# Optimization experiments

Hardware: AMD Instinct MI355X
Metric: run time of the kernel (lower is better)

Reference implementation:

```python
"""Hybrid streaming-encoder trunk (chunk-causal, CHUNK = 64 frames).

Each of DEPTH layers computes
  h   = RMSNorm(x)
  one combined input projection of h, with its columns partitioned into
      FoX q/k/v/forget-gate | MLA q-latent, kv-latent, rotary key | retention q/k/v/gate | 3 branch gates
  A   = forgetting attention (FoX): softmax(q.k/sqrt(d) + c_t - c_s), c = cumsum(log sigmoid(forget logits)), s <= t
  B   = multi-head latent attention (DeepSeek-V3): low-rank q and kv latents, decoupled shared rotary key, chunk-causal mask
  C   = multi-scale retention (RetNet), chunkwise-recurrent form, rotary q/k, per-head RMS norm, swish output gate
  m   = sum_i sigmoid(gate_i(h)) * (branch_i @ W_branch_i)        (per-channel gated merge, each term D_MODEL wide)
  x   = x + m @ W_out
  x   = x + ConvFFN(RMSNorm(x)):  (gelu(causal_dwconv3(h W_up)) * (h W_gate)) W_down
followed by a final RMSNorm.

Inputs : x (BATCH, SEQ, D_MODEL) float32; per-layer parameters stacked on a leading DEPTH axis.
Output : (BATCH, SEQ, D_MODEL).
"""
import jax
import jax.numpy as jnp
from jax import lax
import numpy as np

D_MODEL = 2048
BATCH = 8
SEQ = 4096
DEPTH = 4

CHUNK = 64
Q_BLOCK = 128
NORM_EPS = 1e-6
ROPE_THETA = 10000.0

FOX_HEADS = 6
FOX_DH = 128
FOX_W = FOX_HEADS * FOX_DH
FORGET_BIAS_CENTER = 3.0

MLA_HEADS = 6
MLA_NOPE = 128
MLA_ROPE = 64
MLA_V = 128
MLA_Q_LORA = 512
MLA_KV_LORA = 256
MLA_W = MLA_HEADS * MLA_V

RET_HEADS = 4
RET_DK = 128
RET_DV = 256
RET_QK_W = RET_HEADS * RET_DK
RET_V_W = RET_HEADS * RET_DV

N_BRANCH = 3

D_FF = 5632
CONV_W = 3

IN_SPLITS = (FOX_W, FOX_W, FOX_W, FOX_HEADS,
             MLA_Q_LORA, MLA_KV_LORA, MLA_ROPE,
             RET_QK_W, RET_QK_W, RET_V_W, RET_V_W,
             N_BRANCH * D_MODEL)
IN_WIDTH = sum(IN_SPLITS)


def rms_norm(x, g):
    xf = x.astype(jnp.float32)
    y = xf * lax.rsqrt(jnp.mean(xf * xf, axis=-1, keepdims=True) + NORM_EPS)
    return (y * g.astype(jnp.float32)).astype(x.dtype)


def apply_rope(x):
    s, d = x.shape[1], x.shape[-1]
    pos = jnp.arange(s, dtype=jnp.float32)
    inv_freq = ROPE_THETA ** (-jnp.arange(0, d, 2, dtype=jnp.float32) / d)
    ang = pos[:, None] * inv_freq[None, :]
    cos = jnp.cos(ang)[None, :, None, :]
    sin = jnp.sin(ang)[None, :, None, :]
    xf = x.astype(jnp.float32)
    x1, x2 = xf[..., : d // 2], xf[..., d // 2:]
    return jnp.concatenate([x1 * cos - x2 * sin, x2 * cos + x1 * sin], axis=-1).astype(x.dtype)


def block_attention(q, k, v, scale, frame_causal, log_decay_cum):
    '''Softmax attention swept over 128-query blocks.
    q, k: (B, H, S, dq); v: (B, H, S, dv); log_decay_cum: (B, H, S) float32 or None.
    frame_causal: key s visible iff s <= t; otherwise chunk-causal (chunk(s) <= chunk(t)).
    Each query block only reads keys up to its (chunk-aligned) end.'''
    s_len = q.shape[2]
    outs = []
    for s0 in range(0, s_len, Q_BLOCK):
        s1 = s0 + Q_BLOCK
        logits = jnp.einsum('bhqd,bhkd->bhqk', q[:, :, s0:s1], k[:, :, :s1]).astype(jnp.float32) * scale
        if log_decay_cum is not None:
            logits = logits + log_decay_cum[:, :, s0:s1, None] - log_decay_cum[:, :, None, :s1]
        q_pos = jnp.arange(s0, s1)
        k_pos = jnp.arange(s1)
        if frame_causal:
            mask = k_pos[None, :] <= q_pos[:, None]
        else:
            mask = (k_pos // CHUNK)[None, :] <= (q_pos // CHUNK)[:, None]
        p = jax.nn.softmax(jnp.where(mask, logits, -jnp.inf), axis=-1).astype(v.dtype)
        outs.append(jnp.einsum('bhqk,bhkd->bhqd', p, v[:, :, :s1]))
    return jnp.concatenate(outs, axis=2)


def fox_mixer(q, k, v, f_logit, b_f):
    b, s = q.shape[:2]
    def heads(t):
        return t.reshape(b, s, FOX_HEADS, FOX_DH).transpose(0, 2, 1, 3)
    log_f = jax.nn.log_sigmoid(f_logit.astype(jnp.float32) + b_f.astype(jnp.float32))
    c = jnp.cumsum(log_f, axis=1).transpose(0, 2, 1)
    o = block_attention(heads(q), heads(k), heads(v), FOX_DH ** -0.5, True, c)
    return o.transpose(0, 2, 1, 3).reshape(b, s, FOX_W)


def mla_mixer(c_q, c_kv, k_rope, q_norm_g, kv_norm_g, w_uq, w_ukv):
    b, s = c_q.shape[:2]
    q = (rms_norm(c_q, q_norm_g) @ w_uq).reshape(b, s, MLA_HEADS, MLA_NOPE + MLA_ROPE)
    q = jnp.concatenate([q[..., :MLA_NOPE], apply_rope(q[..., MLA_NOPE:])], axis=-1)
    kv = (rms_norm(c_kv, kv_norm_g) @ w_ukv).reshape(b, s, MLA_HEADS, MLA_NOPE + MLA_V)
    k_nope, v = kv[..., :MLA_NOPE], kv[..., MLA_NOPE:]
    k_r = apply_rope(k_rope[:, :, None, :])
    k = jnp.concatenate([k_nope, jnp.broadcast_to(k_r, (b, s, MLA_HEADS, MLA_ROPE))], axis=-1)
    o = block_attention(q.transpose(0, 2, 1, 3), k.transpose(0, 2, 1, 3), v.transpose(0, 2, 1, 3),
                        (MLA_NOPE + MLA_ROPE) ** -0.5, False, None)
    return o.transpose(0, 2, 1, 3).reshape(b, s, MLA_W)


def retention_mixer(q, k, v, g):
    b, s = q.shape[:2]
    n = s // CHUNK
    dt = v.dtype
    q = apply_rope(q.reshape(b, s, RET_HEADS, RET_DK))
    k = apply_rope(k.reshape(b, s, RET_HEADS, RET_DK)) * (RET_DK ** -0.5)
    qc = q.reshape(b, n, CHUNK, RET_HEADS, RET_DK)
    kc = k.reshape(b, n, CHUNK, RET_HEADS, RET_DK)
    vc = v.reshape(b, n, CHUNK, RET_HEADS, RET_DV)
    log_gamma = jnp.log(1.0 - 2.0 ** (-5.0 - jnp.arange(RET_HEADS, dtype=jnp.float32)))
    idx = jnp.arange(CHUNK, dtype=jnp.float32)
    intra_decay = jnp.exp(log_gamma[:, None, None] * jnp.abs(idx[:, None] - idx[None, :]))
    state_in = jnp.exp(log_gamma[:, None] * (CHUNK - 1 - idx)[None, :])
    cross_decay = jnp.exp(log_gamma[:, None] * (idx + 1.0)[None, :])
    chunk_decay = jnp.exp(log_gamma * CHUNK)
    scores = jnp.einsum('bnjhd,bnlhd->bnhjl', qc, kc) * intra_decay.astype(dt)
    intra = jnp.einsum('bnhjl,bnlhe->bnjhe', scores, vc)
    kv_chunk = jnp.einsum('bnlhd,hl,bnlhe->nbhde', kc, state_in.astype(dt), vc).astype(jnp.float32)
    def step(state, kv_n):
        return chunk_decay[None, :, None, None] * state + kv_n, state
    _, prev = lax.scan(step, jnp.zeros((b, RET_HEADS, RET_DK, RET_DV), jnp.float32), kv_chunk)
    cross = jnp.einsum('bnjhd,nbhde->bnjhe', qc, prev.astype(dt)) * cross_decay.T[None, None, :, :, None].astype(dt)
    o = (intra + cross).reshape(b, s, RET_HEADS, RET_DV).astype(jnp.float32)
    o = o * lax.rsqrt(jnp.mean(o * o, axis=-1, keepdims=True) + NORM_EPS)
    return o.reshape(b, s, RET_V_W).astype(dt) * jax.nn.silu(g)


def conv_ffn(h, w_up, w_gate, conv_w, conv_b, w_down):
    s = h.shape[1]
    u = h @ w_up
    u_pad = jnp.pad(u, ((0, 0), (CONV_W - 1, 0), (0, 0)))
    u_conv = conv_b + sum(conv_w[i] * u_pad[:, i:i + s] for i in range(CONV_W))
    return (jax.nn.gelu(u_conv) * (h @ w_gate)) @ w_down


def _normal(key, shape, fan_in):
    return jax.random.normal(key, shape, jnp.float32) * (fan_in ** -0.5)


def _gain(key, shape):
    return 1.0 + 0.02 * jax.random.normal(key, shape, jnp.float32)


def setup_inputs(seed: int = 0) -> dict:
    key = jax.random.key(seed)
    ks = jax.random.split(key, 20)
    L, D = DEPTH, D_MODEL
    return {
        'x': jax.random.normal(ks[0], (BATCH, SEQ, D), jnp.float32),
        'norm1_g': _gain(ks[1], (L, D)),
        'w_in': _normal(ks[2], (L, D, IN_WIDTH), D),
        'mla_q_norm_g': _gain(ks[3], (L, MLA_Q_LORA)),
        'mla_kv_norm_g': _gain(ks[4], (L, MLA_KV_LORA)),
        'mla_w_uq': _normal(ks[5], (L, MLA_Q_LORA, MLA_HEADS * (MLA_NOPE + MLA_ROPE)), MLA_Q_LORA),
        'mla_w_ukv': _normal(ks[6], (L, MLA_KV_LORA, MLA_HEADS * (MLA_NOPE + MLA_V)), MLA_KV_LORA),
        'fox_b_f': FORGET_BIAS_CENTER + 0.1 * jax.random.normal(ks[7], (L, FOX_HEADS), jnp.float32),
        'w_br_fox': _normal(ks[8], (L, FOX_W, D), FOX_W),
        'w_br_mla': _normal(ks[9], (L, MLA_W, D), MLA_W),
        'w_br_ret': _normal(ks[10], (L, RET_V_W, D), RET_V_W),
        'w_out': _normal(ks[11], (L, D, D), D),
        'norm2_g': _gain(ks[12], (L, D)),
        'ffn_w_up': _normal(ks[13], (L, D, D_FF), D),
        'ffn_w_gate': _normal(ks[14], (L, D, D_FF), D),
        'ffn_conv_w': _normal(ks[15], (L, CONV_W, D_FF), CONV_W),
        'ffn_conv_b': 0.02 * jax.random.normal(ks[16], (L, D_FF), jnp.float32),
        'ffn_w_down': _normal(ks[17], (L, D_FF, D), D_FF),
        'final_norm_g': _gain(ks[18], (D,)),
    }


def reference(x, norm1_g, w_in, mla_q_norm_g, mla_kv_norm_g, mla_w_uq, mla_w_ukv, fox_b_f,
              w_br_fox, w_br_mla, w_br_ret, w_out, norm2_g, ffn_w_up, ffn_w_gate,
              ffn_conv_w, ffn_conv_b, ffn_w_down, final_norm_g):
    b, s, d = x.shape
    split_points = [int(p) for p in np.cumsum(IN_SPLITS)[:-1]]
    for i in range(DEPTH):
        h = rms_norm(x, norm1_g[i])
        (fq, fk, fv, ff, mq, mkv, mkr, rq, rk, rv, rg, gates) = jnp.split(h @ w_in[i], split_points, axis=-1)
        a = fox_mixer(fq, fk, fv, ff, fox_b_f[i])
        bm = mla_mixer(mq, mkv, mkr, mla_q_norm_g[i], mla_kv_norm_g[i], mla_w_uq[i], mla_w_ukv[i])
        c = retention_mixer(rq, rk, rv, rg)
        g = jax.nn.sigmoid(gates.astype(jnp.float32)).astype(x.dtype).reshape(b, s, N_BRANCH, d)
        merged = (g[:, :, 0] * (a @ w_br_fox[i])
                  + g[:, :, 1] * (bm @ w_br_mla[i])
                  + g[:, :, 2] * (c @ w_br_ret[i]))
        x = x + merged @ w_out[i]
        x = x + conv_ffn(rms_norm(x, norm2_g[i]), ffn_w_up[i], ffn_w_gate[i],
                         ffn_conv_w[i], ffn_conv_b[i], ffn_w_down[i])
    return rms_norm(x, final_norm_g)
```

## Files before the change

kernel.hip:

```cpp
#include <hip/hip_runtime.h>
#include <cstdio>
#include <cstdint>
#include <cmath>
#ifndef MK_PER_PHASE
#define MK_PER_PHASE 0
#endif
#include <cstring>
namespace pg8 {
#define PG8_LAS __attribute__((address_space(3)))
typedef unsigned short bf16_t;
typedef short bf16x8 __attribute__((ext_vector_type(8)));
typedef float f32x4 __attribute__((ext_vector_type(4)));
typedef unsigned u32x4 __attribute__((ext_vector_type(4)));
constexpr int BM = 256, BK = 64, HALF = 128, HTB = HALF * BK * 2  , STAGE_BYTES = 8 * HTB, NXCD = 8, WGM = 8;

__host__ __device__ __forceinline__ int lds_byte(int r, int c) { const int st = (r >> 4) * 2 + (c >> 5), rr = r & 15, cc = c & 31, ob = rr * 64 + cc * 2; return st * 1024 + (ob ^ (((ob >> 9) & 1) << 5)); }
__host__ __device__ __forceinline__ void stage_rc(int b, int& R, int& C) { const int st = b / 1024, sb = b % 1024, swz = sb ^ (((sb >> 9) & 1) << 5); R = (st >> 1) * 16 + swz / 64; C = (st & 1) * 32 + (swz % 64) / 2; }
__host__ __device__ __forceinline__ int perm32(int rho) { const int n = rho >> 4, i = rho & 15; return 8 * (i >> 2) + 4 * n + (i & 3); }

struct Unit { int pm, pn; };
struct Gemm { const bf16_t* A; const bf16_t* Bt; int M, N, K; };

struct StaticOrder {
    int nM, nN, nwg, G, c;
// ... 229 lines not shown
            PG8_STAGE(PG8_SB(1, 1), b3 + hstepB, voffB);
            PG8_WAIT_V(6); PG8_BAR; PG8_MMA(1, 1, At, B1); PG8_BAR;
            }
        }
        if constexpr (ALIGN_EPI) { if (wr == 0) PG8_BAR; }
        if constexpr (!Epi::AFTER_DRAIN) { E(acc, cur, wr, wc, fr, fq); S.done(cur); }
        if (!has_next) break;
        if (nxt.sub == 0) {
#pragma unroll
        for (int a = 0; a < 2; ++a)
#pragma unroll
            for (int b = 0; b < 2; ++b)
#pragma unroll
                for (int m = 0; m < 4; ++m)
#pragma unroll
                    for (int n = 0; n < 2; ++n) acc[a][b][m][n] = (f32x4){0.f, 0.f, 0.f, 0.f}; }
        cur = nxt; cA = nA; cB = nB; ++ui; nt = g.nt(cur.sub);
        if constexpr (ALIGN_EPI) { if (wr == 1) PG8_BAR; }
    }
    PG8_WAIT_V(0);
    if constexpr (!ALIGN_EPI) { if (wr == 0) PG8_BAR; }
    PG8_BAR;
    if constexpr (Epi::AFTER_DRAIN) { E.fused(acc, cur, wr, wc, fr, fq, lds, wid, lane); S.done(cur); }
#undef PG8_SA
#undef PG8_SB
#undef PG8_STAGE
#undef PG8_LDA
#undef PG8_LDB
#undef PG8_MMA
#undef PG8_WAIT_V
#undef PG8_WAIT_L
#undef PG8_BAR
#undef PG8_SCHED
}
}

namespace pg8 {
typedef float f32x2 __attribute__((ext_vector_type(2)));
__device__ __forceinline__ unsigned cvt_pk_bf16(float lo, float hi) { unsigned r; asm volatile("v_cvt_pk_bf16_f32 %0, %1, %2" : "=v"(r) : "v"(lo), "v"(hi)); return r; }
__device__ __forceinline__ void store8(bf16_t* p, const f32x4 v0, const f32x4 v1) {
    u32x4 w; w.x = cvt_pk_bf16(v0[0], v0[1]); w.y = cvt_pk_bf16(v0[2], v0[3]); w.z = cvt_pk_bf16(v1[0], v1[1]); w.w = cvt_pk_bf16(v1[2], v1[3]); *(u32x4*)p = w; }
__device__ __forceinline__ float fsigmoid(float x) { return __builtin_amdgcn_rcpf(1.0f + __builtin_amdgcn_exp2f(-1.4426950408889634f * x)); }
__device__ __forceinline__ f32x4 act4(const f32x4 v, const int ACT) {
    if (ACT == 0) return v;
    f32x4 o;
#pragma unroll
    for (int j = 0; j < 4; ++j) { const float s = fsigmoid(v[j]); o[j] = (ACT == 1) ? v[j] * s : s; }
    return o; }
__device__ __forceinline__ void bf8_to_f32(const u32x4 w, f32x4& a, f32x4& b) {
    a[0] = __uint_as_float(w.x << 16); a[1] = __uint_as_float(w.x & 0xffff0000u); a[2] = __uint_as_float(w.y << 16); a[3] = __uint_as_float(w.y & 0xffff0000u);
    b[0] = __uint_as_float(w.z << 16); b[1] = __uint_as_float(w.z & 0xffff0000u); b[2] = __uint_as_float(w.w << 16); b[3] = __uint_as_float(w.w & 0xffff0000u); }

constexpr int SEQ_MASK = 4095;
__device__ __forceinline__ void rope4(const float* tab, const f32x4 a, const f32x4 b, float sc, bf16_t* p1, bf16_t* p2) {
    typedef unsigned u32x2 __attribute__((ext_vector_type(2)));
    const f32x4 t0 = *(const f32x4*)(tab), t1 = *(const f32x4*)(tab + 4);
    const float o10 = (a[0] * t0[0] - b[0] * t0[1]) * sc, o20 = (b[0] * t0[0] + a[0] * t0[1]) * sc;
    const float o11 = (a[1] * t0[2] - b[1] * t0[3]) * sc, o21 = (b[1] * t0[2] + a[1] * t0[3]) * sc;
    const float o12 = (a[2] * t1[0] - b[2] * t1[1]) * sc, o22 = (b[2] * t1[0] + a[2] * t1[1]) * sc;
    const float o13 = (a[3] * t1[2] - b[3] * t1[3]) * sc, o23 = (b[3] * t1[2] + a[3] * t1[3]) * sc;
    u32x2 w1, w2; w1.x = cvt_pk_bf16(o10, o11); w1.y = cvt_pk_bf16(o12, o13); w2.x = cvt_pk_bf16(o20, o21); w2.y = cvt_pk_bf16(o22, o23);
    *(u32x2*)p1 = w1; *(u32x2*)p2 = w2;
}
#define EPI_FENCE() asm volatile("" ::: "memory")

struct EpiInProj {
    static constexpr bool PERM = true, AFTER_DRAIN = false;
    unsigned char* ws; size_t o_fqkv, o_cq, o_ckv, o_kr, o_rq, o_rk, o_rv, o_rg, o_gates, o_ff, o_t128, o_t64; int skip;
    __device__ __forceinline__ void plain(const f32x4 (&acc)[2][2][4][2], bf16_t* dst, int ld, int colbase, int act, int row0, int wc, int fq) const {
        const int col0 = colbase + wc * 32 + 8 * fq;
#pragma unroll
        for (int ai = 0; ai < 2; ++ai)
#pragma unroll
            for (int m = 0; m < 4; ++m) { bf16_t* rowp = dst + (size_t)(row0 + ai * HALF + m * 16) * ld + col0;
#pragma unroll
                for (int bj = 0; bj < 2; ++bj) { f32x4 v0 = acc[ai][bj][m][0], v1 = acc[ai][bj][m][1];
                    if (act) {
#pragma unroll
                        for (int j = 0; j < 4; ++j) { const float s0 = fsigmoid(v0[j]), s1 = fsigmoid(v1[j]); v0[j] = (act == 1) ? v0[j] * s0 : s0; v1[j] = (act == 1) ? v1[j] * s1 : s1; } }
                    if (skip == 2) { u32x4 w; w.x = cvt_pk_bf16(v0[0], v0[1]); w.y = cvt_pk_bf16(v0[2], v0[3]); w.z = cvt_pk_bf16(v1[0], v1[1]); w.w = cvt_pk_bf16(v1[2], v1[3]); asm volatile("" :: "v"(w)); }
                    else store8(rowp + bj * HALF, v0, v1); }
                EPI_FENCE(); }
    }
    __device__ __forceinline__ void rope128(const f32x4 (&acc)[2][2][4][2], bf16_t* dst, int t, float sc, int row0, int wc, int fq) const {
        const int x = 32 * wc + 8 * fq, hh = x >> 6, i0 = x & 63, head = 2 * t + hh; const float* T128 = (const float*)(ws + o_t128);
#pragma unroll
        for (int ai = 0; ai < 2; ++ai)
#pragma unroll
            for (int m = 0; m < 4; ++m) { const int row = row0 + ai * HALF + m * 16, pos = row & SEQ_MASK;
                const float* tp = T128 + ((size_t)pos * 64 + i0) * 2; bf16_t* p = dst + (size_t)row * 512 + 128 * head + i0;
                rope4(tp, acc[ai][0][m][0], acc[ai][1][m][0], sc, p, p + 64); rope4(tp + 8, acc[ai][0][m][1], acc[ai][1][m][1], sc, p + 4, p + 68);
                EPI_FENCE(); }
    }
    __device__ __forceinline__ void misc(const f32x4 (&acc)[2][2][4][2], int row0, int wc, int fq) const {
        if (wc == 0) { const int i0 = 8 * fq; const float* T64 = (const float*)(ws + o_t64); bf16_t* kr = (bf16_t*)(ws + o_kr);
#pragma unroll
            for (int ai = 0; ai < 2; ++ai)
#pragma unroll
                for (int m = 0; m < 4; ++m) { const int row = row0 + ai * HALF + m * 16, pos = row & SEQ_MASK;
                    const float* tp = T64 + ((size_t)pos * 32 + i0) * 2; bf16_t* p = kr + (size_t)row * 64 + i0;
                    rope4(tp, acc[ai][0][m][0], acc[ai][1][m][0], 1.0f, p, p + 32); rope4(tp + 8, acc[ai][0][m][1], acc[ai][1][m][1], 1.0f, p + 4, p + 36);
                    EPI_FENCE(); }
        } else if (wc == 1) { if (fq == 0) { float* ff = (float*)(ws + o_ff);
#pragma unroll
            for (int ai = 0; ai < 2; ++ai)
#pragma unroll
                for (int m = 0; m < 4; ++m) { const int row = row0 + ai * HALF + m * 16; float* p = ff + (size_t)row * 8; *(f32x4*)p = acc[ai][0][m][0]; *(f32x4*)(p + 4) = acc[ai][0][m][1]; } } }
    }
    __device__ __forceinline__ void operator()(const f32x4 (&acc)[2][2][4][2], const Unit& u, int wr, int wc, int fr, int fq) const {
        const int pn = u.pn, row0 = u.pm * BM + wr * 64 + fr;
        if (skip == 1) {
#pragma unroll
            for (int ai = 0; ai < 2; ++ai)
#pragma unroll
                for (int bj = 0; bj < 2; ++bj)
#pragma unroll
                    for (int m = 0; m < 4; ++m) asm volatile("" :: "v"(acc[ai][bj][m][0]), "v"(acc[ai][bj][m][1]));
            return; }
        if (pn == 12) misc(acc, row0, wc, fq);
        else if (pn >= 13 && pn < 17) { const bool isk = pn >= 15; rope128(acc, (bf16_t*)(ws + (isk ? o_rk : o_rq)), isk ? pn - 15 : pn - 13, isk ? 0.08838834764831845f : 1.0f, row0, wc, fq); }
        else { size_t off; int ld, cb, act = 0;
            if (pn < 9) { off = o_fqkv; ld = 2304; cb = 256 * pn; }
            else if (pn < 11) { off = o_cq; ld = 512; cb = 256 * (pn - 9); }
            else if (pn == 11) { off = o_ckv; ld = 256; cb = 0; }
            else if (pn < 21) { off = o_rv; ld = 1024; cb = 256 * (pn - 17); }
            else if (pn < 25) { off = o_rg; ld = 1024; cb = 256 * (pn - 21); act = 1; }
            else { off = o_gates; ld = 6144; cb = 256 * (pn - 25); act = 2; }
            plain(acc, (bf16_t*)(ws + off), ld, cb, act, row0, wc, fq); }
    }
};

struct EpiUq {
    static constexpr bool PERM = true, AFTER_DRAIN = false;
    bf16_t* qm; const float* rstd; const float* T64;
    __device__ __forceinline__ void operator()(const f32x4 (&acc)[2][2][4][2], const Unit& u, int wr, int wc, int fr, int fq) const {
        const int pn = u.pn, row0 = u.pm * BM + wr * 64 + fr;
        float rsv[2][4];
#pragma unroll
        for (int ai = 0; ai < 2; ++ai)
#pragma unroll
            for (int m = 0; m < 4; ++m) rsv[ai][m] = rstd[row0 + ai * HALF + m * 16];
        if (pn < 3) {
#pragma unroll
            for (int ai = 0; ai < 2; ++ai)
#pragma unroll
                for (int m = 0; m < 4; ++m) { const int row = row0 + ai * HALF + m * 16; const float rs = rsv[ai][m];
#pragma unroll
                    for (int bj = 0; bj < 2; ++bj) store8(qm + (size_t)row * 1152 + 192 * (2 * pn + bj) + 32 * wc + 8 * fq, acc[ai][bj][m][0] * rs, acc[ai][bj][m][1] * rs);
                    EPI_FENCE(); }
        } else { const int head = (pn == 3) ? wc : 4 + wc; if (head < 6) { const int i0 = 8 * fq;
#pragma unroll
            for (int ai = 0; ai < 2; ++ai)
#pragma unroll
                for (int m = 0; m < 4; ++m) { const int row = row0 + ai * HALF + m * 16, pos = row & SEQ_MASK; const float rs = rsv[ai][m];
                    const float* tp = T64 + ((size_t)pos * 32 + i0) * 2; bf16_t* p = qm + (size_t)row * 1152 + 192 * head + 128 + i0;
                    rope4(tp, acc[ai][0][m][0], acc[ai][1][m][0], rs, p, p + 32); rope4(tp + 8, acc[ai][0][m][1], acc[ai][1][m][1], rs, p + 4, p + 36);
                    EPI_FENCE(); } } }
    }
};
struct EpiUkv {
    static constexpr bool PERM = true, AFTER_DRAIN = false;
    bf16_t* kvm; const float* rstd;
    __device__ __forceinline__ void operator()(const f32x4 (&acc)[2][2][4][2], const Unit& u, int wr, int wc, int fr, int fq) const {
        const int row0 = u.pm * BM + wr * 64 + fr, col0 = u.pn * BM + wc * 32 + 8 * fq;
        float rsv[2][4];
#pragma unroll
        for (int ai = 0; ai < 2; ++ai)
#pragma unroll
            for (int m = 0; m < 4; ++m) rsv[ai][m] = rstd[row0 + ai * HALF + m * 16];
#pragma unroll
        for (int ai = 0; ai < 2; ++ai)
#pragma unroll
            for (int m = 0; m < 4; ++m) { const int row = row0 + ai * HALF + m * 16; const float rs = rsv[ai][m];
#pragma unroll
                for (int bj = 0; bj < 2; ++bj) store8(kvm + (size_t)row * 1536 + col0 + bj * HALF, acc[ai][bj][m][0] * rs, acc[ai][bj][m][1] * rs);
                EPI_FENCE(); }
    }
};
template <int PASS> struct EpiMerge {
    static constexpr bool PERM = true, AFTER_DRAIN = false;
    const bf16_t* gates; float* tmp; bf16_t* out;
    __device__ __forceinline__ void operator()(const f32x4 (&acc)[2][2][4][2], const Unit& u, int wr, int wc, int fr, int fq) const {
        const int row0 = u.pm * BM + wr * 64 + fr, col0 = u.pn * BM + wc * 32 + 8 * fq;
#pragma unroll
        for (int ai = 0; ai < 2; ++ai)
#pragma unroll
            for (int m = 0; m < 4; ++m) { const int row = row0 + ai * HALF + m * 16;
#pragma unroll
                for (int bj = 0; bj < 2; ++bj) { const int col = col0 + bj * HALF;
                    f32x4 g0, g1; bf8_to_f32(*(const u32x4*)(gates + (size_t)row * 6144 + 2048 * PASS + col), g0, g1);
                    f32x4 v0 = g0 * acc[ai][bj][m][0], v1 = g1 * acc[ai][bj][m][1];
                    float* tp = tmp + (size_t)row * 2048 + col;
                    if (PASS > 0) { v0 += *(const f32x4*)tp; v1 += *(const f32x4*)(tp + 4); }
                    if (PASS < 2) { *(f32x4*)tp = v0; *(f32x4*)(tp + 4) = v1; }
                    else store8(out + (size_t)row * 2048 + col, v0, v1);
                    EPI_FENCE(); } }
    }
};
struct EpiMergeM {
    static constexpr bool PERM = true, AFTER_DRAIN = false;
    const bf16_t* gates; bf16_t* out;
    __device__ __forceinline__ void operator()(f32x4 (&acc)[2][2][4][2], const UnitM& u, int wr, int wc, int fr, int fq) const {
        int t_ = threadIdx.x; asm volatile("" : "+v"(t_)); (void)fr; (void)fq; const int lrow0 = wr * 64 + (t_ & 15), lcol0 = wc * 32 + 8 * ((t_ >> 4) & 3);
        const int sub = u.sub;
#pragma unroll
        for (int ai = 0; ai < 2; ++ai) {
            u32x4 ga[4][2], gb[4][2];
#pragma unroll
            for (int m = 0; m < 4; ++m)
#pragma unroll
                for (int bj = 0; bj < 2; ++bj) { const bf16_t* gp = gates + ((size_t)u.pm * BM + lrow0 + ai * HALF + m * 16) * 6144 + 2048 * sub + u.pn * BM + lcol0 + bj * HALF;
                    ga[m][bj] = *(const u32x4*)gp; if (sub < 2) gb[m][bj] = *(const u32x4*)(gp + 2048); }
#pragma unroll
            for (int m = 0; m < 4; ++m)
#pragma unroll
                for (int bj = 0; bj < 2; ++bj) { f32x4 a0, a1; bf8_to_f32(ga[m][bj], a0, a1);
#pragma unroll
                    for (int j = 0; j < 4; ++j) { a0[j] = fmaxf(a0[j], 1e-30f); a1[j] = fmaxf(a1[j], 1e-30f); }
                    if (sub < 2) { f32x4 b0, b1; bf8_to_f32(gb[m][bj], b0, b1);
#pragma unroll
                        for (int j = 0; j < 4; ++j) { a0[j] *= __builtin_amdgcn_rcpf(fmaxf(b0[j], 1e-30f)); a1[j] *= __builtin_amdgcn_rcpf(fmaxf(b1[j], 1e-30f)); }
                        acc[ai][bj][m][0] *= a0; acc[ai][bj][m][1] *= a1; }
                    else store8(out + ((size_t)u.pm * BM + lrow0 + ai * HALF + m * 16) * 2048 + u.pn * BM + lcol0 + bj * HALF, acc[ai][bj][m][0] * a0, acc[ai][bj][m][1] * a1); }
            EPI_FENCE(); }
    }
};
struct EpiResid {
    static constexpr bool PERM = true, AFTER_DRAIN = false;
    bf16_t* xb;
    __device__ __forceinline__ void operator()(const f32x4 (&acc)[2][2][4][2], const Unit& u, int wr, int wc, int fr, int fq) const {
        int t_ = threadIdx.x; asm volatile("" : "+v"(t_)); (void)fr; (void)fq;
        const int row0 = u.pm * BM + wr * 64 + (t_ & 15), col0 = u.pn * BM + wc * 32 + 8 * ((t_ >> 4) & 3);
#pragma unroll
        for (int ai = 0; ai < 2; ++ai) {
            u32x4 b[4][2];
#pragma unroll
            for (int m = 0; m < 4; ++m)
#pragma unroll
                for (int bj = 0; bj < 2; ++bj) b[m][bj] = *(const u32x4*)(xb + (size_t)(row0 + ai * HALF + m * 16) * 4096 + col0 + bj * HALF);
#pragma unroll
            for (int m = 0; m < 4; ++m)
#pragma unroll
                for (int bj = 0; bj < 2; ++bj) { f32x4 x0, x1; bf8_to_f32(b[m][bj], x0, x1);
                    store8(xb + (size_t)(row0 + ai * HALF + m * 16) * 4096 + col0 + bj * HALF, x0 + acc[ai][bj][m][0], x1 + acc[ai][bj][m][1]); }
            EPI_FENCE(); }
    }
};
__device__ __forceinline__ float gelu_gate(float xc, float g) {
    const float z = xc * __builtin_fmaf(0.044715f * xc, xc, 1.0f);
    return xc * __builtin_amdgcn_rcpf(1.0f + __builtin_amdgcn_exp2f(-2.3022081985378545f * z)) * g;
}
template <int CTRL> __device__ __forceinline__ float dpp_f(float old, float src) {
    return __builtin_bit_cast(float, __builtin_amdgcn_update_dpp(__builtin_bit_cast(int, old), __builtin_bit_cast(int, src), CTRL, 0xf, 0xf, false)); }
struct EpiConvAct {
    static constexpr bool PERM = true, AFTER_DRAIN = false;
    bf16_t* act; float* utail; float* uhead; float* ghead; const float* cw; const float* cb; PG8_LAS float* xbuf;
    __device__ __forceinline__ void operator()(const f32x4 (&acc)[2][2][4][2], const Unit& u, int wr_, int wc_, int fr_, int fq_) const {
        int t_ = threadIdx.x; asm volatile("" : "+v"(t_)); const int fr = t_ & 15, fq = (t_ >> 4) & 3, wr = wr_, wc = wc_; (void)fr_; (void)fq_;
        const int lc = 32 * wc + 8 * fq, f0 = u.pn * HALF + lc;
        if (fr >= 14) {
#pragma unroll
            for (int ai = 0; ai < 2; ++ai) { PG8_LAS float* xp = xbuf + ((2 * ai + wr) * 2 + (fr - 14)) * 128 + lc; *(PG8_LAS f32x4*)xp = acc[ai][0][3][0]; *(PG8_LAS f32x4*)(xp + 4) = acc[ai][0][3][1]; }
            if (wr == 1) { float* tp = utail + ((size_t)u.pm * 2 + (fr - 14)) * 5632 + f0; *(f32x4*)tp = acc[1][0][3][0]; *(f32x4*)(tp + 4) = acc[1][0][3][1]; } }
        if (fr < 2 && wr == 0) { const size_t o = ((size_t)u.pm * 2 + fr) * 5632 + f0;
            *(f32x4*)(uhead + o) = acc[0][0][0][0]; *(f32x4*)(uhead + o + 4) = acc[0][0][0][1]; *(f32x4*)(ghead + o) = acc[0][1][0][0]; *(f32x4*)(ghead + o + 4) = acc[0][1][0][1]; }
        asm volatile("s_waitcnt lgkmcnt(0)" ::: "memory"); __builtin_amdgcn_s_barrier(); asm volatile("" ::: "memory");
        float w0[8], w1[8], w2[8], bb[8];
#pragma unroll
        for (int h = 0; h < 2; ++h) { const f32x4 a = *(const f32x4*)(cw + f0 + 4 * h), b = *(const f32x4*)(cw + 5632 + f0 + 4 * h), c = *(const f32x4*)(cw + 2 * 5632 + f0 + 4 * h), d = *(const f32x4*)(cb + f0 + 4 * h);
// ... 84 lines not shown
    auto rx = __builtin_amdgcn_permlane32_swap(a.x, b.x, false, false); auto ry = __builtin_amdgcn_permlane32_swap(a.y, b.y, false, false);
    const u32x4 w = {rx[0], ry[0], rx[1], ry[1]}; *(u32x4*)row_pair_base = w; }
struct UnitPtrs {
    const bf16_t* Q; int ldq;
    const bf16_t* K; int ldk;
    const bf16_t* V; int ldv;
    const bf16_t* KR;
    const float* bias;
    const bf16_t* G;
    bf16_t* O; int ldo;
    int P0;
    float c2;
    const bf16_t* ST;
    int T0;
};
template <int MODE>
__device__ __forceinline__ void mixer_unit(const UnitPtrs& U, ATT_LAS char* lds, unsigned* qhead, volatile ATT_LAS unsigned* slot) {
    constexpr bool ROPE = (MODE == 1);
    constexpr int NQ = ROPE ? 12 : 8;
    constexpr int K_OFF = 0, KR_OFF = 32768, V_OFF = (MODE == 1) ? 49152 : 32768, V_SZ = (MODE == 2) ? 32768 : 16384, BIAS_OFF = 65536, SCR_OFF = 98304;
    int tid_ = threadIdx.x; asm volatile("" : "+v"(tid_));
    const int tid = tid_, wid = __builtin_amdgcn_readfirstlane(tid >> 6), lane = tid & 63, r32 = lane & 31, hi = lane >> 5;
    const int rg = (MODE == 2) ? (wid >> 1) : wid;
    const int vhalf = (MODE == 2) ? (wid & 1) : 0;
    const int qlo = U.P0 + 32 * rg;
    const int tbase = (MODE == 2) ? (U.T0 >> 6) : 0;
    const int NT = (U.P0 + ((MODE == 2) ? 128 : 256)) / 64 - tbase;
    const int tlast = (qlo >> 6) - tbase;
    bf16x8 qr[NQ];
    { const bf16_t* qp = U.Q + (size_t)(32 * rg + r32) * U.ldq + hi * 8;
#pragma unroll
      for (int d0 = 0; d0 < NQ; ++d0) qr[d0] = *(const bf16x8*)(qp + d0 * 16); }
    const int sr = tid >> 4, sc = (tid & 15) * 8;
    const int kws = KSWZ(sr, sc * 2), vst0 = v_st(sr, sc), vst1 = v_st(32 + sr, sc);
    const int rr = tid >> 3, rc = (tid & 7) * 8, krs = KSWZ64(rr, rc * 2);
    const int vbase = (int)(unsigned)(uintptr_t)(lds + V_OFF) + v_rd_base(lane) + vhalf * SHM_T;
    bf16x8 st_k0, st_k1, st_v0, st_v1, st_v2, st_v3, st_r;
#define ST_LOAD(kb_) do { const bf16_t* kp_ = U.K + (size_t)((kb_) + sr) * U.ldk + sc; st_k0 = *(const bf16x8*)kp_; st_k1 = *(const bf16x8*)(kp_ + (size_t)32 * U.ldk); \
        const bf16_t* vp_ = U.V + (size_t)((kb_) + sr) * U.ldv + sc; st_v0 = *(const bf16x8*)vp_; st_v1 = *(const bf16x8*)(vp_ + (size_t)32 * U.ldv); \
        if (MODE == 2) { st_v2 = *(const bf16x8*)(vp_ + 128); st_v3 = *(const bf16x8*)(vp_ + (size_t)32 * U.ldv + 128); } \
        if (MODE == 1) { st_r = *(const bf16x8*)(U.KR + (size_t)((kb_) + rr) * 64 + rc); } } while (0)
#define ST_WRITE(bf) do { ATT_LAS char* kd_ = lds + K_OFF + (bf) * SHM_T; *(ATT_LAS bf16x8*)(kd_ + kws) = st_k0; *(ATT_LAS bf16x8*)(kd_ + kws + 32 * 256) = st_k1; \
        ATT_LAS char* vd_ = lds + V_OFF + (bf) * V_SZ; *(ATT_LAS bf16x8*)(vd_ + vst0) = st_v0; *(ATT_LAS bf16x8*)(vd_ + vst1) = st_v1; \
        if (MODE == 2) { *(ATT_LAS bf16x8*)(vd_ + SHM_T + vst0) = st_v2; *(ATT_LAS bf16x8*)(vd_ + SHM_T + vst1) = st_v3; } \
        if (MODE == 1) { *(ATT_LAS bf16x8*)(lds + KR_OFF + (bf) * 8192 + krs) = st_r; } } while (0)
    float m_reg = -1e30f, l_reg = 0.f; f32x16 o[4] = {};
    float colf[(MODE == 2) ? 32 : 1];
    if (MODE == 2) {
#pragma unroll
        for (int r = 0; r < 16; ++r) { const int c = (r & 3) + 8 * (r >> 2); colf[r] = __builtin_amdgcn_exp2f(-U.c2 * (float)c); colf[16 + r] = __builtin_amdgcn_exp2f(-U.c2 * (float)(c + 32)); } }
    const int qpos = qlo + r32;
#define TIDX(t) ((MODE == 0) ? (NT - 1 - (t)) : (t))
    ST_LOAD((tbase + TIDX(0)) * 64);
    if (MODE == 0) { const int nk = U.P0 + 256; ATT_LAS float* bl = (ATT_LAS float*)(lds + BIAS_OFF); for (int i = tid; i < nk; i += 512) bl[i] = -U.bias[i]; }
    ST_WRITE(0);
    __syncthreads();
    if (MODE == 2) { if (U.ST) {
        const bf16_t* sp = U.ST + (size_t)(vhalf * 128 + r32) * 128 + hi * 8;
        bf16x8 sa[4][8];
#pragma unroll
        for (int d0 = 0; d0 < 4; ++d0)
#pragma unroll
            for (int ks = 0; ks < 8; ++ks) sa[d0][ks] = *(const bf16x8*)(sp + (size_t)d0 * 32 * 128 + ks * 16);
#pragma unroll
        for (int d0 = 0; d0 < 4; ++d0)
#pragma unroll
            for (int ks = 0; ks < 8; ++ks) o[d0] = __builtin_amdgcn_mfma_f32_32x32x16_bf16(sa[d0][ks], qr[ks], o[d0], 0, 0, 0);
        const float rf = __builtin_amdgcn_exp2f(U.c2 * (float)(qpos - U.T0 + 1));
#pragma unroll
        for (int d0 = 0; d0 < 4; ++d0)
#pragma unroll
            for (int r = 0; r < 16; ++r) o[d0][r] *= rf; } }
#define STEP(t, B) do { const int t_ = TIDX(t); const bool more_ = ((t) + 1 < NT); \
        if (more_) ST_LOAD((tbase + TIDX((t) + 1)) * 64); \
        if (t_ <= tlast) { f32x16 p0, p1; bf16x8 pa0, pa1, pa2, pa3; \
            qkt<ROPE>(p0, p1, lds + K_OFF + (B) * SHM_T, lds + KR_OFF + (B) * 8192, r32, hi, qr); \
            const int dq = qpos - (tbase + t_) * 64 - 4 * hi; \
            if (MODE == 2) { \
                if (t_ < tlast) { const float rowf = __builtin_amdgcn_exp2f(U.c2 * (float)dq);     \
                    _Pragma("unroll") for (int r = 0; r < 16; ++r) { p0[r] *= rowf * colf[r]; p1[r] *= rowf * colf[16 + r]; } \
                } else { \
                    _Pragma("unroll") for (int r = 0; r < 16; ++r) { const int c = (r & 3) + 8 * (r >> 2); \
                        p0[r] *= __builtin_amdgcn_exp2f(U.c2 * fabsf((float)(dq - c))); p1[r] *= __builtin_amdgcn_exp2f(U.c2 * fabsf((float)(dq - c - 32))); } } \
            } else { \
                if (MODE == 0) { const ATT_LAS float* bl = (const ATT_LAS float*)(lds + BIAS_OFF) + t_ * 64 + 4 * hi; \
                    _Pragma("unroll") for (int g = 0; g < 4; ++g) { const f32x4 b0 = *(const ATT_LAS f32x4*)(bl + 8 * g), b1 = *(const ATT_LAS f32x4*)(bl + 32 + 8 * g); \
                        _Pragma("unroll") for (int j = 0; j < 4; ++j) { p0[4 * g + j] = fmaf(p0[4 * g + j], U.c2, b0[j]); p1[4 * g + j] = fmaf(p1[4 * g + j], U.c2, b1[j]); } } \
                    if (t_ == tlast) { const float NEG = -__builtin_inff(); \
                        _Pragma("unroll") for (int r = 0; r < 16; ++r) { const int c = (r & 3) + 8 * (r >> 2); if (dq - c < 0) p0[r] = NEG; if (dq - c - 32 < 0) p1[r] = NEG; } } \
                } else { _Pragma("unroll") for (int r = 0; r < 16; ++r) { p0[r] *= U.c2; p1[r] *= U.c2; } } \
                float pmax = p0[0]; \
                _Pragma("unroll") for (int r = 1; r < 16; ++r) pmax = fmaxf(pmax, p0[r]); \
                _Pragma("unroll") for (int r = 0; r < 16; ++r) pmax = fmaxf(pmax, p1[r]); \
                pmax = swap_max(pmax); \
                if (__any(pmax > m_reg + ((MODE == 1) ? 8.0f : 0.0f))) { const float mn = fmaxf(m_reg, pmax), alpha = __builtin_amdgcn_exp2f(m_reg - mn); m_reg = mn; l_reg *= alpha; \
                    _Pragma("unroll") for (int d_ = 0; d_ < 4; ++d_) _Pragma("unroll") for (int r = 0; r < 16; ++r) o[d_][r] *= alpha; } \
                float ps = 0.f; \
                _Pragma("unroll") for (int r = 0; r < 16; ++r) { p0[r] = __builtin_amdgcn_exp2f(p0[r] - m_reg); p1[r] = __builtin_amdgcn_exp2f(p1[r] - m_reg); ps += p0[r] + p1[r]; } \
                ps = swap_sum(ps); l_reg += ps; \
            } \
            pack_p(p0, p1, pa0, pa1, pa2, pa3); \
            pv_tile_T(o, vbase + (B) * V_SZ, pa0, pa1, pa2, pa3); } \
        if (more_) ST_WRITE((B) ^ 1); \
        __syncthreads(); } while (0)
    for (int t = 0; t < NT; t += 2) { STEP(t, 0); STEP(t + 1, 1); }
#undef STEP
#undef TIDX
#undef ST_LOAD
#undef ST_WRITE
    unsigned tk = 0u; if (tid == 0) tk = __hip_atomic_fetch_add(qhead, 1u, __ATOMIC_RELAXED, __HIP_MEMORY_SCOPE_AGENT);
    bf16_t* orow = U.O + (size_t)(32 * rg + r32) * U.ldo + vhalf * 128 + 8 * hi;
    if (MODE == 2) {
        float ss = 0.f;
#pragma unroll
        for (int d0 = 0; d0 < 4; ++d0)
#pragma unroll
            for (int r = 0; r < 16; ++r) ss += o[d0][r] * o[d0][r];
        ss = swap_sum(ss);
        ATT_LAS float* scr = (ATT_LAS float*)(lds + SCR_OFF);
        if (hi == 0) scr[wid * 32 + r32] = ss;
        __syncthreads();
        const float tot = ss + scr[(wid ^ 1) * 32 + r32];
        const float rstd = __builtin_amdgcn_rsqf(tot * (1.0f / 256.0f) + 1e-6f);
        const bf16_t* grow = U.G + (size_t)(32 * rg + r32) * 1024 + vhalf * 128 + 4 * hi;
#pragma unroll
        for (int d0 = 0; d0 < 4; ++d0)
#pragma unroll
            for (int gp = 0; gp < 4; gp += 2) { u32x2 w[2];
#pragma unroll
                for (int e = 0; e < 2; ++e) { const int g = gp + e; const u32x2 gw = *(const u32x2*)(grow + 32 * d0 + 8 * g);
                    const float g0 = __uint_as_float(gw.x << 16), g1 = __uint_as_float(gw.x & 0xffff0000u), g2 = __uint_as_float(gw.y << 16), g3 = __uint_as_float(gw.y & 0xffff0000u);
                    w[e].x = cvtpk(o[d0][4 * g] * rstd * g0, o[d0][4 * g + 1] * rstd * g1); w[e].y = cvtpk(o[d0][4 * g + 2] * rstd * g2, o[d0][4 * g + 3] * rstd * g3); }
                store_pair16(orow + 32 * d0 + 8 * gp, w[0], w[1]); }
        __syncthreads();
    } else {
        const float inv = 1.0f / l_reg;
#pragma unroll
        for (int d0 = 0; d0 < 4; ++d0)
#pragma unroll
            for (int gp = 0; gp < 4; gp += 2) { u32x2 w[2];
#pragma unroll
                for (int e = 0; e < 2; ++e) { const int g = gp + e; w[e].x = cvtpk(o[d0][4 * g] * inv, o[d0][4 * g + 1] * inv); w[e].y = cvtpk(o[d0][4 * g + 2] * inv, o[d0][4 * g + 3] * inv); }
                store_pair16(orow + 32 * d0 + 8 * gp, w[0], w[1]); }
// ... 133 lines not shown
            const unsigned tg = og / nx;
            if (og + 1u == (tg + 1u) * nx) xb_add(&bar[XB_TOPGEN], 1u);
            else XB_SPIN(xb_ld(&bar[XB_TOPGEN]) == tg, bar);
            __builtin_amdgcn_fence(__ATOMIC_ACQUIRE, "agent");
            xb_add(&bar[XB_XGEN(bx)], 1u);
            asm volatile("s_waitcnt vmcnt(0)" ::: "memory");
        } else {
            XB_SPIN(xb_ld(&bar[XB_XGEN(bx)]) == gen, bar);
            __builtin_amdgcn_fence(__ATOMIC_ACQUIRE, "agent");
            asm volatile("s_waitcnt vmcnt(0)" ::: "memory");
        }
    }
    __syncthreads();
}

__device__ __forceinline__ float wave_sum(float v, int lane) {
#pragma unroll
    for (int o = 1; o < 64; o <<= 1) v += __builtin_bit_cast(float, __builtin_amdgcn_ds_bpermute((lane ^ o) << 2, __builtin_bit_cast(int, v)));
    return v;
}
__device__ __forceinline__ double lane_up_d(double v, int lane, int o) {
    const int src = (lane >= o ? lane - o : lane) << 2; const unsigned long long u = __builtin_bit_cast(unsigned long long, v);
    const unsigned lo = (unsigned)__builtin_amdgcn_ds_bpermute(src, (int)(unsigned)u), hi = (unsigned)__builtin_amdgcn_ds_bpermute(src, (int)(unsigned)(u >> 32));
    return __builtin_bit_cast(double, ((unsigned long long)hi << 32) | lo);
}
__device__ __forceinline__ void wconv_item(const float* W, int ldw, int src, int valid, const float* kscale, bf16* dst, int K, int k0, LAS float* scr, int lane) {
    const int j = lane & 31; const bool ok = j < valid;
    float wv[32];
#pragma unroll
    for (int i = 0; i < 32; ++i) { const int kk = 2 * i + (lane >> 5); wv[i] = ok ? W[(size_t)(k0 + kk) * ldw + src + j] : 0.f; }
    if (kscale) {
#pragma unroll
        for (int i = 0; i < 32; ++i) wv[i] *= kscale[k0 + 2 * i + (lane >> 5)]; }
#pragma unroll
    for (int i = 0; i < 32; ++i) scr[(2 * i + (lane >> 5)) * 33 + j] = wv[i];
    LDS_WAIT(); asm volatile("" ::: "memory");
    const int c = lane & 7;
#pragma unroll
    for (int jj = 0; jj < 4; ++jj) { const int n = (lane >> 3) + 8 * jj; const LAS float* s = scr + (8 * c) * 33 + n;
        v4u o; o.x = pk2(s[0 * 33], s[1 * 33]); o.y = pk2(s[2 * 33], s[3 * 33]); o.z = pk2(s[4 * 33], s[5 * 33]); o.w = pk2(s[6 * 33], s[7 * 33]);
        *(v4u*)(dst + (size_t)n * K + k0 + 8 * c) = o; }
    LDS_WAIT(); asm volatile("" ::: "memory");
}
__device__ __forceinline__ void inproj_src(int g, int& src, int& valid) {
    const int n = g * 32; valid = 32;
    if (n < 2304) src = n;
    else if (n < 2816) src = 2310 + (n - 2304);
    else if (n < 3072) src = 2822 + (n - 2816);
    else if (n < 3328) { const int p = n - 3072; if (p == 0) src = 3078; else if (p == 32) { src = 2304; valid = 6; } else if (p == 128) src = 3110; else { src = 0; valid = 0; } }
    else if (n < 4352) { const int base = (n < 3840) ? 3142 : 3654; const int p = (n < 3840) ? n - 3328 : n - 3840; const int t = p >> 8, q = p & 255, bj = q >> 7, x = q & 127, hh = x >> 6, i = x & 63;
        src = base + 128 * (2 * t + hh) + 64 * bj + i; }
    else if (n < 5376) src = 4166 + (n - 4352);
    else if (n < 6400) src = 5190 + (n - 5376);
    else src = 6214 + (n - 6400);
}
__device__ __forceinline__ void uq_src(int g, int& src, int& valid) {
    const int n = g * 32; valid = 32;
    if (n < 768) { const int t = n >> 8, q = n & 255, bj = q >> 7, x = q & 127; src = 192 * (2 * t + bj) + x; }
    else { const int t4 = (n >= 1024) ? 1 : 0; const int q = n - 768 - 256 * t4, bj = q >> 7, x = q & 127, hh = (x >> 5) + 4 * t4; if (hh < 6) src = 192 * hh + 128 + 32 * bj; else { src = 0; valid = 0; } }
}

struct Args {
    const float* in[19]; float* out; unsigned char* ws;
    float invf128[64]; float invf64[32];
    int ph_lo, ph_hi;
};

static_assert(sizeof(Args) == 560, "Args layout");

#define KAS __attribute__((address_space(4)))
#define GAS1 __attribute__((address_space(1)))
__device__ __forceinline__ const KAS char* karg_base() { size_t z = 0; asm volatile("" : "+s"(z)); return (const KAS char*)__builtin_amdgcn_kernarg_segment_ptr() + z; }
__device__ __forceinline__ const float* arg_in(int i) { typedef const GAS1 float* gp; return (const float*)(*(const KAS gp*)(karg_base() + 8 * i)); }
__device__ __forceinline__ float* arg_out() { typedef GAS1 float* gp; return (float*)(*(const KAS gp*)(karg_base() + 152)); }
__device__ __forceinline__ unsigned char* arg_ws() { typedef GAS1 unsigned char* gp; return (unsigned char*)(*(const KAS gp*)(karg_base() + 160)); }
__device__ __forceinline__ float arg_invf128(int i) { return *(const KAS float*)(karg_base() + 168 + 4 * i); }
__device__ __forceinline__ float arg_invf64(int i) { return *(const KAS float*)(karg_base() + 424 + 4 * i); }
struct Ctx { int tid, lane, wave, G, vcu, gw, NGW; LAS unsigned char* lds; unsigned char* ws; };
__device__ __forceinline__ Ctx ctx_local(const Ctx& C0) { Ctx C = C0; int t_ = threadIdx.x; asm volatile("" : "+v"(t_)); C.tid = t_; C.lane = t_ & 63; size_t z_ = 0; asm volatile("" : "+s"(C.wave), "+s"(C.gw), "+s"(C.vcu), "+s"(z_)); C.ws = arg_ws() + z_; return C; }

constexpr int XPITCH = 4096;
__device__ __forceinline__ void cvt8(const v4u w, float (&v)[8]) {
    v[0] = __uint_as_float(w.x << 16); v[1] = __uint_as_float(w.x & 0xffff0000u); v[2] = __uint_as_float(w.y << 16); v[3] = __uint_as_float(w.y & 0xffff0000u);
    v[4] = __uint_as_float(w.z << 16); v[5] = __uint_as_float(w.z & 0xffff0000u); v[6] = __uint_as_float(w.w << 16); v[7] = __uint_as_float(w.w & 0xffff0000u); }
__device__ __forceinline__ void rows_rmsnorm_first(const Ctx& C0, const float* x, const float* gain, bf16* xb, bf16* out) { const Ctx C = ctx_local(C0);
    f32x4 g[8];
#pragma unroll
    for (int j = 0; j < 8; ++j) g[j] = ((const f32x4*)gain + C.lane)[64 * j];
    for (int m = C.gw; m < M; m += 2 * C.NGW) {
        const int m2 = m + C.NGW; const bool has2 = m2 < M;
        const f32x4* xa = (const f32x4*)(x + (size_t)m * DM) + C.lane; const f32x4* xq = (const f32x4*)(x + (size_t)(has2 ? m2 : m) * DM) + C.lane;
        f32x4 va[8], vb[8]; float sa = 0.f, sb = 0.f;
#pragma unroll
        for (int j = 0; j < 8; ++j) va[j] = xa[64 * j];
#pragma unroll
        for (int j = 0; j < 8; ++j) vb[j] = xq[64 * j];
#pragma unroll
        for (int j = 0; j < 8; ++j) { sa += (va[j].x * va[j].x + va[j].y * va[j].y) + (va[j].z * va[j].z + va[j].w * va[j].w); sb += (vb[j].x * vb[j].x + vb[j].y * vb[j].y) + (vb[j].z * vb[j].z + vb[j].w * vb[j].w); }
        const float ra = __builtin_amdgcn_rsqf(wave_sum(sa, C.lane) * (1.0f / DM) + NORM_EPS), rb = __builtin_amdgcn_rsqf(wave_sum(sb, C.lane) * (1.0f / DM) + NORM_EPS);
        unsigned long long* oa = (unsigned long long*)(out + (size_t)m * DM) + C.lane; unsigned long long* ya = (unsigned long long*)(xb + (size_t)m * XPITCH) + C.lane;
#pragma unroll
        for (int j = 0; j < 8; ++j) { oa[64 * j] = (unsigned long long)pk2(va[j].x * ra * g[j].x, va[j].y * ra * g[j].y) | ((unsigned long long)pk2(va[j].z * ra * g[j].z, va[j].w * ra * g[j].w) << 32);
            ya[64 * j] = (unsigned long long)pk2(va[j].x, va[j].y) | ((unsigned long long)pk2(va[j].z, va[j].w) << 32); }
        if (has2) { unsigned long long* ob = (unsigned long long*)(out + (size_t)m2 * DM) + C.lane; unsigned long long* yb = (unsigned long long*)(xb + (size_t)m2 * XPITCH) + C.lane;
#pragma unroll
            for (int j = 0; j < 8; ++j) { ob[64 * j] = (unsigned long long)pk2(vb[j].x * rb * g[j].x, vb[j].y * rb * g[j].y) | ((unsigned long long)pk2(vb[j].z * rb * g[j].z, vb[j].w * rb * g[j].w) << 32);
// ... 339 lines not shown
```

Before: 19.28 ms.

## Precompute gate ratios in in-projection epilogue and fold MLA query scale

The in-projection epilogue now computes sigmoid for paired branch gates and stores the ratio g0/g1 alongside a bf16-rounded g1. This lets the merge epilogue apply the first gate with a plain multiply and skip one gate load and the per-element clamp and division. The MLA softmax scale (with log2e) is folded into the q-latent RMS scaling, which removes the per-score multiply in the attention inner loop for non-bias modes. The bias preload is also batched into register loads before the LDS writes. Weight column permutation is updated so gate columns pair up, which adds some rounding risk from storing ratios in bf16.

```diff
diff --git a/kernel.hip b/kernel.hip
--- a/kernel.hip
+++ b/kernel.hip
@@ -305,6 +305,7 @@
     b[0] = __uint_as_float(w.z << 16); b[1] = __uint_as_float(w.z & 0xffff0000u); b[2] = __uint_as_float(w.w << 16); b[3] = __uint_as_float(w.w & 0xffff0000u); }
 
 constexpr int SEQ_MASK = 4095;
+constexpr float MLA_QSCALE = 0.07216878364870322f * 1.4426950408889634f;
 __device__ __forceinline__ void rope4(const float* tab, const f32x4 a, const f32x4 b, float sc, bf16_t* p1, bf16_t* p2) {
     typedef unsigned u32x2 __attribute__((ext_vector_type(2)));
     const f32x4 t0 = *(const f32x4*)(tab), t1 = *(const f32x4*)(tab + 4);
@@ -335,6 +336,22 @@
                     else store8(rowp + bj * HALF, v0, v1); }
                 EPI_FENCE(); }
     }
+    __device__ __forceinline__ void gate_pair(const f32x4 (&acc)[2][2][4][2], bf16_t* dst, int j, int row0, int wc, int fq) const {
+        const int col0 = 128 * j + wc * 32 + 8 * fq;
+#pragma unroll
+        for (int ai = 0; ai < 2; ++ai)
+#pragma unroll
+            for (int m = 0; m < 4; ++m) { bf16_t* rowp = dst + (size_t)(row0 + ai * HALF + m * 16) * 6144 + col0;
+                f32x4 r[2], g[2];
+#pragma unroll
+                for (int n = 0; n < 2; ++n)
+#pragma unroll
+                    for (int e = 0; e < 4; ++e) { const float g0 = fmaxf(fsigmoid(acc[ai][0][m][n][e]), 1e-30f), g1 = fmaxf(fsigmoid(acc[ai][1][m][n][e]), 1e-30f);
+                        const float g1r = __uint_as_float(cvt_pk_bf16(g1, g1) << 16);
+                        g[n][e] = g1r; r[n][e] = g0 * __builtin_amdgcn_rcpf(g1r); }
+                store8(rowp, r[0], r[1]); store8(rowp + 2048, g[0], g[1]);
+                EPI_FENCE(); }
+    }
     __device__ __forceinline__ void rope128(const f32x4 (&acc)[2][2][4][2], bf16_t* dst, int t, float sc, int row0, int wc, int fq) const {
         const int x = 32 * wc + 8 * fq, hh = x >> 6, i0 = x & 63, head = 2 * t + hh; const float* T128 = (const float*)(ws + o_t128);
 #pragma unroll
@@ -370,7 +387,8 @@
 #pragma unroll
                     for (int m = 0; m < 4; ++m) asm volatile("" :: "v"(acc[ai][bj][m][0]), "v"(acc[ai][bj][m][1]));
             return; }
-        if (pn == 12) misc(acc, row0, wc, fq);
+        if (pn >= 25 && pn < 41) gate_pair(acc, (bf16_t*)(ws + o_gates), pn - 25, row0, wc, fq);
+        else if (pn == 12) misc(acc, row0, wc, fq);
         else if (pn >= 13 && pn < 17) { const bool isk = pn >= 15; rope128(acc, (bf16_t*)(ws + (isk ? o_rk : o_rq)), isk ? pn - 15 : pn - 13, isk ? 0.08838834764831845f : 1.0f, row0, wc, fq); }
         else { size_t off; int ld, cb, act = 0;
             if (pn < 9) { off = o_fqkv; ld = 2304; cb = 256 * pn; }
@@ -392,7 +410,7 @@
 #pragma unroll
         for (int ai = 0; ai < 2; ++ai)
 #pragma unroll
-            for (int m = 0; m < 4; ++m) rsv[ai][m] = rstd[row0 + ai * HALF + m * 16];
+            for (int m = 0; m < 4; ++m) rsv[ai][m] = rstd[row0 + ai * HALF + m * 16] * MLA_QSCALE;
         if (pn < 3) {
 #pragma unroll
             for (int ai = 0; ai < 2; ++ai)
@@ -463,11 +481,12 @@
             for (int m = 0; m < 4; ++m)
 #pragma unroll
                 for (int bj = 0; bj < 2; ++bj) { const bf16_t* gp = gates + ((size_t)u.pm * BM + lrow0 + ai * HALF + m * 16) * 6144 + 2048 * sub + u.pn * BM + lcol0 + bj * HALF;
-                    ga[m][bj] = *(const u32x4*)gp; if (sub < 2) gb[m][bj] = *(const u32x4*)(gp + 2048); }
+                    ga[m][bj] = *(const u32x4*)gp; if (sub == 1) gb[m][bj] = *(const u32x4*)(gp + 2048); }
 #pragma unroll
             for (int m = 0; m < 4; ++m)
 #pragma unroll
                 for (int bj = 0; bj < 2; ++bj) { f32x4 a0, a1; bf8_to_f32(ga[m][bj], a0, a1);
+                    if (sub == 0) { acc[ai][bj][m][0] *= a0; acc[ai][bj][m][1] *= a1; continue; }
 #pragma unroll
                     for (int j = 0; j < 4; ++j) { a0[j] = fmaxf(a0[j], 1e-30f); a1[j] = fmaxf(a1[j], 1e-30f); }
                     if (sub < 2) { f32x4 b0, b1; bf8_to_f32(gb[m][bj], b0, b1);
@@ -658,7 +677,11 @@
     const int qpos = qlo + r32;
 #define TIDX(t) ((MODE == 0) ? (NT - 1 - (t)) : (t))
     ST_LOAD((tbase + TIDX(0)) * 64);
-    if (MODE == 0) { const int nk = U.P0 + 256; ATT_LAS float* bl = (ATT_LAS float*)(lds + BIAS_OFF); for (int i = tid; i < nk; i += 512) bl[i] = -U.bias[i]; }
+    if (MODE == 0) { const int nk = U.P0 + 256; ATT_LAS float* bl = (ATT_LAS float*)(lds + BIAS_OFF); float bv[8];
+#pragma unroll
+        for (int j = 0; j < 8; ++j) { const int i = tid + 512 * j; bv[j] = (i < nk) ? U.bias[i] : 0.f; }
+#pragma unroll
+        for (int j = 0; j < 8; ++j) { const int i = tid + 512 * j; if (i < nk) bl[i] = -bv[j]; } }
     ST_WRITE(0);
     __syncthreads();
     if (MODE == 2) { if (U.ST) {
@@ -694,7 +717,7 @@
                         _Pragma("unroll") for (int j = 0; j < 4; ++j) { p0[4 * g + j] = fmaf(p0[4 * g + j], U.c2, b0[j]); p1[4 * g + j] = fmaf(p1[4 * g + j], U.c2, b1[j]); } } \
                     if (t_ == tlast) { const float NEG = -__builtin_inff(); \
                         _Pragma("unroll") for (int r = 0; r < 16; ++r) { const int c = (r & 3) + 8 * (r >> 2); if (dq - c < 0) p0[r] = NEG; if (dq - c - 32 < 0) p1[r] = NEG; } } \
-                } else { _Pragma("unroll") for (int r = 0; r < 16; ++r) { p0[r] *= U.c2; p1[r] *= U.c2; } } \
+                }                                                         \
                 float pmax = p0[0]; \
                 _Pragma("unroll") for (int r = 1; r < 16; ++r) pmax = fmaxf(pmax, p0[r]); \
                 _Pragma("unroll") for (int r = 0; r < 16; ++r) pmax = fmaxf(pmax, p1[r]); \
@@ -934,6 +957,7 @@
         src = base + 128 * (2 * t + hh) + 64 * bj + i; }
     else if (n < 5376) src = 4166 + (n - 4352);
     else if (n < 6400) src = 5190 + (n - 5376);
+    else if (n < 10496) { const int q = n - 6400, j = q >> 8, bj = (q >> 7) & 1, x = q & 127; src = 6214 + 2048 * bj + 128 * j + x; }
     else src = 6214 + (n - 6400);
 }
 __device__ __forceinline__ void uq_src(int g, int& src, int& valid) {
```

New measurement: 19.21 ms. About the same (-0.3%).
